# Kernel tuning notes

Measured on AMD Instinct MI355X. Metric: run time of the kernel, lower is better.

The kernel has to match this reference:

```python
import jax, jax.numpy as jnp
from jax import lax

D_MODEL = 1024
BATCH = 2
SEQ = 8192
DEPTH = 1

HEAD_DIM = 64
N_RWKV_HEADS = 8
RWKV_WIDTH = N_RWKV_HEADS * HEAD_DIM
DECAY_LORA = 64
AAA_LORA = 64
GATE_LORA = 128
GN_EPS = 64e-5
N_Q_HEADS = 8
N_KV_HEADS = 2
Q_PER_KV = N_Q_HEADS // N_KV_HEADS
ATTN_WIDTH = N_Q_HEADS * HEAD_DIM
KV_WIDTH = N_KV_HEADS * HEAD_DIM
WINDOW = 128
BLOCK = 128
RWKV_COLS = 3 * RWKV_WIDTH + DECAY_LORA + AAA_LORA + GATE_LORA
ATTN_COLS = ATTN_WIDTH + 2 * KV_WIDTH
IN_COLS = RWKV_COLS + ATTN_COLS
MIX_WIDTH = RWKV_WIDTH + ATTN_WIDTH
D_FF = 2816
NORM_EPS = 1e-5


def rms_norm(x, g):
    xf = x.astype(jnp.float32)
    y = xf * lax.rsqrt(jnp.mean(xf * xf, axis=-1, keepdims=True) + NORM_EPS)
    return (y * g.astype(jnp.float32)).astype(x.dtype)


def swiglu(x, w_gate, w_up, w_down):
    return (jax.nn.silu(x @ w_gate) * (x @ w_up)) @ w_down


def rwkv7_time_mix(p, shift_mix, w0, w2, a0, a2, g2, k_k, k_a, r_k, ln_w, ln_b):
    f32 = jnp.float32
    B, S, _ = p.shape
    H, N = N_RWKV_HEADS, HEAD_DIM
    p = p.astype(f32)
    p_prev = jnp.pad(p, ((0, 0), (1, 0), (0, 0)))[:, :-1]
    p = p + (p_prev - p) * shift_mix.astype(f32)
    cuts = [RWKV_WIDTH, 2 * RWKV_WIDTH, 3 * RWKV_WIDTH,
            3 * RWKV_WIDTH + DECAY_LORA, 3 * RWKV_WIDTH + DECAY_LORA + AAA_LORA]
    r, k, v, w_lo, a_lo, g_lo = jnp.split(p, cuts, axis=-1)
    w = -jax.nn.softplus(-(w0.astype(f32) + jnp.tanh(w_lo) @ w2.astype(f32))) - 0.5
    a = jax.nn.sigmoid(a0.astype(f32) + a_lo @ a2.astype(f32))
    g = jax.nn.sigmoid(g_lo) @ g2.astype(f32)
    kk = (k * k_k.astype(f32)).reshape(B, S, H, N)
    kk = kk / jnp.maximum(jnp.sqrt(jnp.sum(kk * kk, axis=-1, keepdims=True)), 1e-12)
    k = k * (1.0 + (a - 1.0) * k_a.astype(f32))
    rh, kh, vh, ah = [t.reshape(B, S, H, N) for t in (r, k, v, a)]
    decay = jnp.exp(-jnp.exp(w)).reshape(B, S, H, N)
    bh = kk * ah

    def step(state, inp):
        r_t, w_t, k_t, v_t, kk_t, b_t = inp
        sa = jnp.einsum('bhvk,bhk->bhv', state, -kk_t)
        state = (state * w_t[:, :, None, :] + sa[..., None] * b_t[:, :, None, :]
                 + v_t[..., None] * k_t[:, :, None, :])
        return state, jnp.einsum('bhvk,bhk->bhv', state, r_t)

    seq_first = lambda t: jnp.moveaxis(t, 1, 0)
    s0 = jnp.zeros((B, H, N, N), f32)
    _, o = lax.scan(step, s0, tuple(seq_first(t) for t in (rh, decay, kh, vh, kk, bh)))
    o = jnp.moveaxis(o, 0, 1)
    mu = jnp.mean(o, axis=-1, keepdims=True)
    var = jnp.mean(jnp.square(o - mu), axis=-1, keepdims=True)
    o = ((o - mu) * lax.rsqrt(var + GN_EPS)).reshape(B, S, RWKV_WIDTH)
    o = o * ln_w.astype(f32) + ln_b.astype(f32)
    bonus = jnp.sum(rh * kh * r_k.astype(f32), axis=-1, keepdims=True) * vh
    return (o + bonus.reshape(B, S, RWKV_WIDTH)) * g


def sliding_window_sink_attention(q, k, v, sinks):
    f32 = jnp.float32
    B, S, _ = q.shape
    nb = S // BLOCK
    qb = q.astype(f32).reshape(B, nb, BLOCK, N_KV_HEADS, Q_PER_KV, HEAD_DIM)
    kb = k.astype(f32).reshape(B, nb, BLOCK, N_KV_HEADS, HEAD_DIM)
    vb = v.astype(f32).reshape(B, nb, BLOCK, N_KV_HEADS, HEAD_DIM)

    def with_prev_block(t):
        prev = jnp.pad(t, ((0, 0), (1, 0), (0, 0), (0, 0), (0, 0)))[:, :-1]
        return jnp.concatenate([prev, t], axis=2)

    kb, vb = with_prev_block(kb), with_prev_block(vb)
    scores = jnp.einsum('bnqhgd,bnkhd->bnhgqk', qb, kb) * (HEAD_DIM ** -0.5)
    qi = jnp.arange(BLOCK)[:, None]
    kj = jnp.arange(2 * BLOCK)[None, :]
    dist = qi + BLOCK - kj
    band = (dist >= 0) & (dist < WINDOW)
    valid = band[None] & ((jnp.arange(nb)[:, None, None] > 0) | (kj[None] >= BLOCK))
    scores = jnp.where(valid[None, :, None, None], scores, -jnp.inf)
    sink = jnp.broadcast_to(sinks.astype(f32).reshape(N_KV_HEADS, Q_PER_KV, 1, 1),
                            scores.shape[:-1] + (1,))
    probs = jax.nn.softmax(jnp.concatenate([scores, sink], axis=-1), axis=-1)[..., :-1]
    out = jnp.einsum('bnhgqk,bnkhd->bnqhgd', probs, vb)
    return out.reshape(B, S, ATTN_WIDTH)


def setup_inputs(seed: int = 0) -> dict:
    key = jax.random.key(seed)
    ks = jax.random.split(key, 26)
    L, D, F, R = DEPTH, D_MODEL, D_FF, RWKV_WIDTH
    nrm = lambda i, shape, scale: scale * jax.random.normal(ks[i], shape, jnp.float32)
    chan = jnp.arange(R, dtype=jnp.float32) / (R - 1)
    w0_base = -5.5 + 5.0 * chan ** 0.85
    return {
        'x': nrm(0, (BATCH, SEQ, D), 1.0),
        'norm_ffn1': 1.0 + nrm(1, (L, D), 0.01),
        'ffn1_gate': nrm(2, (L, D, F), D ** -0.5),
        'ffn1_up': nrm(3, (L, D, F), D ** -0.5),
        'ffn1_down': nrm(4, (L, F, D), F ** -0.5),
        'norm_mix': 1.0 + nrm(5, (L, D), 0.01),
        'w_in': nrm(6, (L, D, IN_COLS), D ** -0.5),
        'b_in_attn': nrm(7, (L, ATTN_COLS), 0.01),
        'rwkv_shift_mix': jax.random.uniform(ks[8], (L, RWKV_COLS), jnp.float32),
        'rwkv_w0': w0_base[None, :] + nrm(9, (L, R), 0.1),
        'rwkv_w2': nrm(10, (L, DECAY_LORA, R), 0.1 * DECAY_LORA ** -0.5),
        'rwkv_a0': nrm(11, (L, R), 0.1),
        'rwkv_a2': nrm(12, (L, AAA_LORA, R), AAA_LORA ** -0.5),
        'rwkv_g2': nrm(13, (L, GATE_LORA, R), GATE_LORA ** -0.5),
        'rwkv_k_k': 0.85 + nrm(14, (L, R), 0.05),
        'rwkv_k_a': 1.0 + nrm(15, (L, R), 0.05),
        'rwkv_r_k': nrm(16, (L, N_RWKV_HEADS, HEAD_DIM), 0.1),
        'rwkv_ln_w': 1.0 + nrm(17, (L, R), 0.01),
        'rwkv_ln_b': nrm(18, (L, R), 0.01),
        'attn_sinks': nrm(19, (L, N_Q_HEADS), 1.0),
        'w_out': nrm(20, (L, MIX_WIDTH, D), 0.5 * MIX_WIDTH ** -0.5),
        'norm_ffn2': 1.0 + nrm(21, (L, D), 0.01),
        'ffn2_gate': nrm(22, (L, D, F), D ** -0.5),
        'ffn2_up': nrm(23, (L, D, F), D ** -0.5),
        'ffn2_down': nrm(24, (L, F, D), F ** -0.5),
        'norm_final': 1.0 + nrm(25, (D,), 0.01),
    }


def reference(x, norm_ffn1, ffn1_gate, ffn1_up, ffn1_down, norm_mix, w_in, b_in_attn,
              rwkv_shift_mix, rwkv_w0, rwkv_w2, rwkv_a0, rwkv_a2, rwkv_g2, rwkv_k_k, rwkv_k_a,
              rwkv_r_k, rwkv_ln_w, rwkv_ln_b, attn_sinks, w_out, norm_ffn2, ffn2_gate, ffn2_up,
              ffn2_down, norm_final):
    for l in range(DEPTH):
        h = rms_norm(x, norm_ffn1[l])
        x = x + 0.5 * swiglu(h, ffn1_gate[l], ffn1_up[l], ffn1_down[l])
        h = rms_norm(x, norm_mix[l])
        p = h @ w_in[l]
        p_rwkv = p[..., :RWKV_COLS]
        p_attn = p[..., RWKV_COLS:] + b_in_attn[l]
        q, k, v = jnp.split(p_attn, [ATTN_WIDTH, ATTN_WIDTH + KV_WIDTH], axis=-1)
        o_rwkv = rwkv7_time_mix(p_rwkv, rwkv_shift_mix[l], rwkv_w0[l], rwkv_w2[l], rwkv_a0[l],
                                rwkv_a2[l], rwkv_g2[l], rwkv_k_k[l], rwkv_k_a[l], rwkv_r_k[l],
                                rwkv_ln_w[l], rwkv_ln_b[l])
        o_attn = sliding_window_sink_attention(q, k, v, attn_sinks[l])
        mixed = jnp.concatenate([o_rwkv.astype(x.dtype), o_attn.astype(x.dtype)], axis=-1)
        x = x + mixed @ w_out[l]
        h = rms_norm(x, norm_ffn2[l])
        x = x + 0.5 * swiglu(h, ffn2_gate[l], ffn2_up[l], ffn2_down[l])
    return rms_norm(x, norm_final)
```

## Files before the change

### kernel.hip

```cpp
#include <hip/hip_runtime.h>
#include <hip/hip_cooperative_groups.h>
#include <cstdio>
#include <cstdint>
namespace cg = cooperative_groups;
namespace pg8 {
#define PG8_LAS __attribute__((address_space(3)))
typedef unsigned short bf16_t;
typedef short bf16x8 __attribute__((ext_vector_type(8)));
typedef float f32x4 __attribute__((ext_vector_type(4)));
typedef unsigned u32x4 __attribute__((ext_vector_type(4)));
constexpr int BM = 256, BK = 64, HALF = 128, HTB = HALF * BK * 2  , STAGE_BYTES = 8 * HTB, NXCD = 8, WGM = 8;

__host__ __device__ __forceinline__ int lds_byte(int r, int c) { const int st = (r >> 4) * 2 + (c >> 5), rr = r & 15, cc = c & 31, ob = rr * 64 + cc * 2; return st * 1024 + (ob ^ (((ob >> 9) & 1) << 5)); }
__host__ __device__ __forceinline__ void stage_rc(int b, int& R, int& C) { const int st = b / 1024, sb = b % 1024, swz = sb ^ (((sb >> 9) & 1) << 5); R = (st >> 1) * 16 + swz / 64; C = (st & 1) * 32 + (swz % 64) / 2; }
__host__ __device__ __forceinline__ int perm32(int rho) { const int n = rho >> 4, i = rho & 15; return 8 * (i >> 2) + 4 * n + (i & 3); }

struct Unit { int pm, pn; };
struct Gemm { const bf16_t* A; const bf16_t* Bt; int M, N, K; };

struct StaticOrder {
    int nM, nN, nwg, G, c;
    __host__ __device__ void init(int M, int N, int G_, int c_) { nM = M / BM; nN = N / BM; nwg = nM * nN; G = G_; c = c_; }
    __host__ __device__ bool next(int i, Unit& u) const {
        const long L = (long)i * G + c; if (L >= nwg) return false;
// ... 232 lines not shown

#define LAS __attribute__((address_space(3)))
typedef unsigned short bf16;
typedef unsigned v4u __attribute__((ext_vector_type(4)));
typedef unsigned v2u __attribute__((ext_vector_type(2)));
typedef float f32x4 __attribute__((ext_vector_type(4)));
typedef float f32x2 __attribute__((ext_vector_type(2)));
typedef short bf16x8 __attribute__((ext_vector_type(8)));
using pg8::cvt_pk_bf16;
__device__ __forceinline__ float bflo(unsigned u) { return __uint_as_float(u << 16); }
__device__ __forceinline__ float bfhi(unsigned u) { return __uint_as_float(u & 0xffff0000u); }
template <int CTRL> __device__ __forceinline__ float dpp_mov(float x) { return __builtin_bit_cast(float, __builtin_amdgcn_update_dpp(0, __builtin_bit_cast(int, x), CTRL, 0xF, 0xF, true)); }
__device__ __forceinline__ float sum16(float x) { x += dpp_mov<0xB1>(x); x += dpp_mov<0x4E>(x); x += dpp_mov<0x141>(x); x += dpp_mov<0x140>(x); return x; }
__device__ __forceinline__ float max16(float x) { x = fmaxf(x, dpp_mov<0xB1>(x)); x = fmaxf(x, dpp_mov<0x4E>(x)); x = fmaxf(x, dpp_mov<0x141>(x)); x = fmaxf(x, dpp_mov<0x140>(x)); return x; }
__device__ __forceinline__ float sum8(float x) { x += dpp_mov<0xB1>(x); x += dpp_mov<0x4E>(x); x += dpp_mov<0x141>(x); return x; }
__device__ __forceinline__ float wave_sum(float v) {
#pragma unroll
    for (int o = 1; o < 64; o <<= 1) v += __shfl_xor(v, o);
    return v;
}

__device__ __forceinline__ int lane_id() { return (int)__builtin_amdgcn_mbcnt_hi(~0u, __builtin_amdgcn_mbcnt_lo(~0u, 0u)); }
#define TIDX ((wave << 6) | lane_id())
struct Params {
    const float* in[26]; float* out; unsigned char* ws; int ph_lo, ph_hi;
};


#define GAS __attribute__((address_space(1)))
__device__ __forceinline__ const float* inp(int i) {
    const __attribute__((address_space(4))) char* ka = (const __attribute__((address_space(4))) char*)__builtin_amdgcn_kernarg_segment_ptr();
    int off = i * 8; asm volatile("" : "+s"(off));
    const float* q = *(const float* const __attribute__((address_space(4)))*)(ka + off);
    return (const float*)(const GAS float*)q;
}

__device__ __forceinline__ void conv_item(const float* W, int K, int N, const float* sc, bf16* WT, int k0, int n0, int drow0, float* scr, int lane) {
#pragma unroll 8
    for (int i = 0; i < 32; ++i) { const int kk = 2 * i + (lane >> 5); float v = W[(size_t)(k0 + kk) * N + n0 + (lane & 31)]; if (sc) v *= sc[k0 + kk]; scr[kk * 33 + (lane & 31)] = v; }
    __builtin_amdgcn_fence(__ATOMIC_RELEASE, "wavefront"); asm volatile("s_waitcnt lgkmcnt(0)" ::: "memory");
    const int c = lane & 7;
#pragma unroll
    for (int j = 0; j < 4; ++j) { const int n = (lane >> 3) + 8 * j; const float* s = scr + (8 * c) * 33 + n;
        v4u o; o.x = cvt_pk_bf16(s[0 * 33], s[1 * 33]); o.y = cvt_pk_bf16(s[2 * 33], s[3 * 33]); o.z = cvt_pk_bf16(s[4 * 33], s[5 * 33]); o.w = cvt_pk_bf16(s[6 * 33], s[7 * 33]);
        *(v4u*)(WT + (size_t)(drow0 + n) * K + k0 + 8 * c) = o; }
    asm volatile("s_waitcnt lgkmcnt(0)" ::: "memory");
}
__device__ __forceinline__ void conv_plain(const float* W, int K, int N, const float* sc, bf16* WT, int item, float* scr, int lane) {
    const int nblk = N / 32, kb = item / nblk, nb = item % nblk; conv_item(W, K, N, sc, WT, 64 * kb, 32 * nb, 32 * nb, scr, lane);
}
__device__ __forceinline__ void conv_gu(const float* W, const float* sc, bf16* WT, int item, int up, float* scr, int lane) {
    const int nblk = FF / 32, kb = item / nblk, nb = item % nblk, n0 = 32 * nb; conv_item(W, DM, FF, sc, WT, 64 * kb, n0, (n0 >> 7) * 256 + up * 128 + (n0 & 127), scr, lane);
}
__device__ __forceinline__ void p0_prologue(const Params& p, unsigned char* lds, int wave, int lane) {
    float* scr = (float*)(lds + wave * 16384);
    unsigned char* ws = p.ws;
    const int gw = blockIdx.x * NWAVES + wave, NGW = gridDim.x * NWAVES;
    constexpr int I_GU = (DM / 64) * (FF / 32), I_DN = (FF / 64) * (DM / 32), I_IN = (DM / 64) * (NIN / 32), I_OUT = (DM / 64) * (DM / 32);
    constexpr int NITEMS = 4 * I_GU + 2 * I_DN + I_IN + I_OUT;
    for (int it = gw; it < NITEMS; it += NGW) {
        int r = it;
        if (r < I_GU) { conv_gu(inp(2), inp(1), (bf16*)(ws + WS_WGU1), r, 0, scr, lane); continue; } r -= I_GU;
        if (r < I_GU) { conv_gu(inp(3), inp(1), (bf16*)(ws + WS_WGU1), r, 1, scr, lane); continue; } r -= I_GU;
        if (r < I_DN) { conv_plain(inp(4), FF, DM, nullptr, (bf16*)(ws + WS_WD1), r, scr, lane); continue; } r -= I_DN;
        if (r < I_IN) { conv_plain(inp(6), DM, NIN, inp(5), (bf16*)(ws + WS_WIN), r, scr, lane); continue; } r -= I_IN;
        if (r < I_OUT) { conv_plain(inp(20), DM, DM, nullptr, (bf16*)(ws + WS_WOUT), r, scr, lane); continue; } r -= I_OUT;
        if (r < I_GU) { conv_gu(inp(22), inp(21), (bf16*)(ws + WS_WGU2), r, 0, scr, lane); continue; } r -= I_GU;
        if (r < I_GU) { conv_gu(inp(23), inp(21), (bf16*)(ws + WS_WGU2), r, 1, scr, lane); continue; } r -= I_GU;
        conv_plain(inp(24), FF, DM, nullptr, (bf16*)(ws + WS_WD2), r, scr, lane);
    }
    { bf16* WL = (bf16*)(ws + WS_WL); const float* w2 = inp(10); const float* a2 = inp(12); const float* g2 = inp(13);
      for (int idx = (blockIdx.x * NTHR + TIDX); idx < 1536 * 128; idx += gridDim.x * NTHR) {
          const int n = idx >> 7, k = (idx & 127) * 2; float v0 = 0.f, v1 = 0.f;
          if (n < 512) { if (k < 64) { v0 = w2[k * 512 + n]; v1 = w2[(k + 1) * 512 + n]; } }
          else if (n < 1024) { if (k >= 64 && k < 128) { v0 = a2[(k - 64) * 512 + n - 512]; v1 = a2[(k - 63) * 512 + n - 512]; } }
          else { if (k >= 128) { v0 = g2[(k - 128) * 512 + n - 1024]; v1 = g2[(k - 127) * 512 + n - 1024]; } }
          *(unsigned*)(WL + (size_t)n * 256 + k) = cvt_pk_bf16(v0, v1); } }
    { const float* x = inp(0); bf16* XB = (bf16*)(ws + WS_XB); float* ss0 = (float*)(ws + WS_SS);
      for (int m = gw; m < M; m += NGW) { const f32x4* xr = (const f32x4*)(x + (size_t)m * DM) + lane; float s = 0.f; f32x4 v[4];
#pragma unroll
          for (int j = 0; j < 4; ++j) { v[j] = xr[64 * j]; s += (v[j][0] * v[j][0] + v[j][1] * v[j][1]) + (v[j][2] * v[j][2] + v[j][3] * v[j][3]); }
          s = wave_sum(s);
          v2u* o8 = (v2u*)(XB + (size_t)m * DM) + lane;
#pragma unroll
          for (int j = 0; j < 4; ++j) { v2u w; w.x = cvt_pk_bf16(v[j][0], v[j][1]); w.y = cvt_pk_bf16(v[j][2], v[j][3]); o8[64 * j] = w; }
          if (lane < 16) ss0[(size_t)m * 16 + lane] = (lane == 0) ? s : 0.f; } }
}

__device__ __forceinline__ void r1_phase(const Params& p, int wave) {
    const bf16* P = (const bf16*)(p.ws + WS_BIG); bf16* LIN = (bf16*)(p.ws + WS_LIN); const float* mix = inp(8);
    for (int idx = blockIdx.x * NTHR + TIDX; idx < M * 32; idx += gridDim.x * NTHR) {
        const int row = idx >> 5, g8 = idx & 31, col = 1536 + 8 * g8; const bool hp = (row & (SEQ - 1)) != 0;
        const v4u c = *(const v4u*)(P + (size_t)row * NIN + col); v4u q = (v4u){0u, 0u, 0u, 0u}; if (hp) q = *(const v4u*)(P + (size_t)(row - 1) * NIN + col);
        const f32x4 m0 = *(const f32x4*)(mix + col), m1 = *(const f32x4*)(mix + col + 4);
        float x[8];
#pragma unroll
        for (int e = 0; e < 4; ++e) { const float c0 = bflo(c[e]), c1 = bfhi(c[e]), q0 = bflo(q[e]), q1 = bfhi(q[e]); const float ma = (e < 2) ? m0[2 * e] : m1[2 * e - 4], mb = (e < 2) ? m0[2 * e + 1] : m1[2 * e - 3];
            x[2 * e] = c0 + (q0 - c0) * ma; x[2 * e + 1] = c1 + (q1 - c1) * mb; }
        if (g8 < 8) {
#pragma unroll
            for (int e = 0; e < 8; ++e) x[e] = tanhf(x[e]);
        } else if (g8 >= 16) {
#pragma unroll
            for (int e = 0; e < 8; ++e) x[e] = 1.0f / (1.0f + expf(-x[e]));
        }
        v4u o; o.x = cvt_pk_bf16(x[0], x[1]); o.y = cvt_pk_bf16(x[2], x[3]); o.z = cvt_pk_bf16(x[4], x[5]); o.w = cvt_pk_bf16(x[6], x[7]);
        *(v4u*)(LIN + (size_t)row * 256 + 8 * g8) = o;
    }
}

constexpr int SC_W = 0, SC_B = 1, SC_K = 2, SC_KK = 3, SC_V = 4, SC_R = 5, SC_O = 6, SC_BC = 7;
template <bool P3> __device__ __forceinline__ void scan_load(const Params& p, float* sm, int b, int h, int t0, int wave) {
    const int tid = TIDX, tt = tid >> 3, c8 = (tid & 7) * 8, hc = h * 64 + c8;
    const bf16* P = (const bf16*)(p.ws + WS_BIG); const float* DEC = (const float*)(p.ws + WS_DEC); const bf16* AA = (const bf16*)(p.ws + WS_AA);
    const float* mix = inp(8); const float* k_k = inp(14); const float* k_a = inp(15); const float* r_k = inp(16);
    const int gr = b * SEQ + t0 + tt; const bool hp = (t0 + tt) > 0;
    const bf16* prow = P + (size_t)gr * NIN + hc;
    float r[8], k[8], v[8];
#define SHIFT_LOAD(dst, off) do { const v4u c_ = *(const v4u*)(prow + (off)); v4u q_ = (v4u){0u, 0u, 0u, 0u}; if (hp) q_ = *(const v4u*)(prow + (off) - NIN); \
        const f32x4 m0_ = *(const f32x4*)(mix + hc + (off)), m1_ = *(const f32x4*)(mix + hc + (off) + 4); \
        _Pragma("unroll") for (int e = 0; e < 4; ++e) { const float c0 = bflo(c_[e]), c1 = bfhi(c_[e]), q0 = bflo(q_[e]), q1 = bfhi(q_[e]); const float ma = (e < 2) ? m0_[2 * e] : m1_[2 * e - 4], mb = (e < 2) ? m0_[2 * e + 1] : m1_[2 * e - 3]; \
            dst[2 * e] = c0 + (q0 - c0) * ma; dst[2 * e + 1] = c1 + (q1 - c1) * mb; } } while (0)
    SHIFT_LOAD(k, 512); SHIFT_LOAD(v, 1024);
    if (P3) SHIFT_LOAD(r, 0);
#undef SHIFT_LOAD
    const f32x4 d0 = *(const f32x4*)(DEC + (size_t)gr * RW + hc), d1 = *(const f32x4*)(DEC + (size_t)gr * RW + hc + 4);
    const v4u av = *(const v4u*)(AA + (size_t)gr * RW + hc);
    const f32x4 kk0 = *(const f32x4*)(k_k + hc), kk1 = *(const f32x4*)(k_k + hc + 4), ka0 = *(const f32x4*)(k_a + hc), ka1 = *(const f32x4*)(k_a + hc + 4);
    float a[8], kk[8], kp[8], bb[8]; float ssq = 0.f;
#pragma unroll
    for (int e = 0; e < 4; ++e) { a[2 * e] = bflo(av[e]); a[2 * e + 1] = bfhi(av[e]); }
#pragma unroll
    for (int e = 0; e < 8; ++e) { const float kkw = (e < 4) ? kk0[e] : kk1[e - 4], kaw = (e < 4) ? ka0[e] : ka1[e - 4];
        kk[e] = k[e] * kkw; ssq += kk[e] * kk[e]; kp[e] = k[e] * (1.0f + (a[e] - 1.0f) * kaw); }
    ssq = sum8(ssq);
    const float inv = 1.0f / fmaxf(sqrtf(ssq), 1e-12f);
#pragma unroll
    for (int e = 0; e < 8; ++e) { kk[e] *= inv; bb[e] = kk[e] * a[e]; }
    float* base = sm + tt * 64 + c8;
    *(f32x4*)(base + SC_W * 4096) = d0; *(f32x4*)(base + SC_W * 4096 + 4) = d1;
    *(f32x4*)(base + SC_B * 4096) = (f32x4){bb[0], bb[1], bb[2], bb[3]}; *(f32x4*)(base + SC_B * 4096 + 4) = (f32x4){bb[4], bb[5], bb[6], bb[7]};
    *(f32x4*)(base + SC_K * 4096) = (f32x4){kp[0], kp[1], kp[2], kp[3]}; *(f32x4*)(base + SC_K * 4096 + 4) = (f32x4){kp[4], kp[5], kp[6], kp[7]};
    *(f32x4*)(base + SC_KK * 4096) = (f32x4){kk[0], kk[1], kk[2], kk[3]}; *(f32x4*)(base + SC_KK * 4096 + 4) = (f32x4){kk[4], kk[5], kk[6], kk[7]};
    *(f32x4*)(base + SC_V * 4096) = (f32x4){v[0], v[1], v[2], v[3]}; *(f32x4*)(base + SC_V * 4096 + 4) = (f32x4){v[4], v[5], v[6], v[7]};
    if (P3) {
        *(f32x4*)(base + SC_R * 4096) = (f32x4){r[0], r[1], r[2], r[3]}; *(f32x4*)(base + SC_R * 4096 + 4) = (f32x4){r[4], r[5], r[6], r[7]};
        const f32x4 rk0 = *(const f32x4*)(r_k + hc), rk1 = *(const f32x4*)(r_k + hc + 4); float bc = 0.f;
#pragma unroll
        for (int e = 0; e < 8; ++e) bc += r[e] * kp[e] * ((e < 4) ? rk0[e] : rk1[e - 4]);
        bc = sum8(bc);
        if ((tid & 7) == 0) sm[SC_BC * 4096 + tt] = bc;
    }
}
template <int RPL, bool WITH_O, bool REAL> __device__ __forceinline__ void scan_run(const float* sm, float (&S)[RPL][4], int cs, int rowbase) {
#pragma unroll 2
    for (int t = 0; t < 64; ++t) {
        const float* st = sm + t * 64 + 4 * cs;
        const f32x4 w4 = *(const f32x4*)(st + SC_W * 4096), b4 = *(const f32x4*)(st + SC_B * 4096), k4 = *(const f32x4*)(st + SC_K * 4096), kk4 = *(const f32x4*)(st + SC_KK * 4096);
        f32x4 r4 = (f32x4){0.f, 0.f, 0.f, 0.f}; if (WITH_O) r4 = *(const f32x4*)(st + SC_R * 4096);
        float vv[RPL];
#pragma unroll
        for (int j = 0; j < RPL; ++j) vv[j] = REAL ? sm[SC_V * 4096 + t * 64 + rowbase + j] : 0.f;
        float oo[RPL];
#pragma unroll
        for (int j = 0; j < RPL; ++j) {
            float sa = (S[j][0] * kk4[0] + S[j][1] * kk4[1]) + (S[j][2] * kk4[2] + S[j][3] * kk4[3]);
            sa = sum16(sa);
#pragma unroll
            for (int c = 0; c < 4; ++c) S[j][c] = S[j][c] * w4[c] + (vv[j] * k4[c] - sa * b4[c]);
            if (WITH_O) { float o = (S[j][0] * r4[0] + S[j][1] * r4[1]) + (S[j][2] * r4[2] + S[j][3] * r4[3]); oo[j] = sum16(o); }
        }
        if (WITH_O) { if (cs == 0) {
#pragma unroll
            for (int j = 0; j < RPL; ++j) ((float*)sm)[SC_O * 4096 + t * 64 + rowbase + j] = oo[j]; } }
    }
}
__device__ __forceinline__ void scan_pass1(const Params& p, float* sm, int wave, int lane) {
    float* PST = (float*)(p.ws + WS_PST); float* LST = (float*)(p.ws + WS_LST);
    const int cs = lane & 15, rg = lane >> 4; const bool real = wave < 4; const int rowbase = (wave & 3) * 16 + rg * 4;
    constexpr int NU = BATCH * (NCH - 1) * 8;
    for (int u = blockIdx.x; u < NU; u += gridDim.x) {
        const int h = u & 7, bc = u >> 3, c = bc % (NCH - 1), b = bc / (NCH - 1);
        float S[4][4];
#pragma unroll
        for (int j = 0; j < 4; ++j)
#pragma unroll
            for (int e = 0; e < 4; ++e) S[j][e] = (!real && (rowbase + j == 4 * cs + e)) ? 1.0f : 0.0f;
        for (int sub = 0; sub < 2; ++sub) {
            __syncthreads();
            scan_load<false>(p, sm, b, h, c * CH + sub * 64, wave);
            __syncthreads();
            if (real) scan_run<4, false, true>(sm, S, cs, rowbase); else scan_run<4, false, false>(sm, S, cs, rowbase);
        }
        float* dst = (real ? LST : PST) + ((size_t)((b * NCH + c) * 8 + h)) * 4096 + rowbase * 64 + 4 * cs;
#pragma unroll
        for (int j = 0; j < 4; ++j) *(f32x4*)(dst + j * 64) = (f32x4){S[j][0], S[j][1], S[j][2], S[j][3]};
    }
}
__device__ __forceinline__ void scan_pass2(const Params& p, float* sm, int wave) {
    const float* PST = (const float*)(p.ws + WS_PST); float* LST = (float*)(p.ws + WS_LST);
    const int lane = lane_id(), tid = (wave << 6) | lane, vb = (blockIdx.x & 7) * (gridDim.x >> 3) + (blockIdx.x >> 3);
    if (vb >= 128) return;
    const int chain = vb >> 3, row = (vb & 7) * 8 + wave, b = chain >> 3, h = chain & 7;
    float* Pb = sm; float* Sw = sm + 8192 + wave * 64;
    constexpr int NS = NCH - 1;
#define UOFF(c) ((size_t)((b * NCH + (c)) * 8 + h) * 4096)
#define LDP(X0, X1, LX, c) do { X0 = *(const f32x4*)(PST + UOFF(c) + tid * 8); X1 = *(const f32x4*)(PST + UOFF(c) + tid * 8 + 4); LX = LST[UOFF(c) + row * 64 + lane]; } while (0)
    f32x4 A0, A1, B0, B1, C0, C1; float LA = 0.f, LB = 0.f, LC = 0.f, Lcur;
    __syncthreads();
    LDP(A0, A1, LA, 0);
    *(f32x4*)(Pb + tid * 8) = A0; *(f32x4*)(Pb + tid * 8 + 4) = A1; Lcur = LA;
    Sw[lane] = 0.f;
    LDP(B0, B1, LB, 1); LDP(C0, C1, LC, 2); LDP(A0, A1, LA, 3);
    __syncthreads();
#define P2STEP(c, X0, X1, LX) do { float Lnx = 0.f; \
        if ((c) + 1 < NS) { float* Pn = Pb + (((c) + 1) & 1) * 4096; *(f32x4*)(Pn + tid * 8) = X0; *(f32x4*)(Pn + tid * 8 + 4) = X1; Lnx = LX; } \
        if ((c) + 4 < NS) LDP(X0, X1, LX, (c) + 4); \
        const float* Pc = Pb + ((c) & 1) * 4096 + lane; float a0 = 0.f, a1 = 0.f, a2 = 0.f, a3 = 0.f; \
        _Pragma("unroll") for (int i = 0; i < 64; i += 4) { const f32x4 s4 = *(const f32x4*)(Sw + i); \
            a0 += s4[0] * Pc[(i + 0) * 64]; a1 += s4[1] * Pc[(i + 1) * 64]; a2 += s4[2] * Pc[(i + 2) * 64]; a3 += s4[3] * Pc[(i + 3) * 64]; } \
        const float sn = ((a0 + a1) + (a2 + a3)) + Lcur; LST[UOFF(c) + row * 64 + lane] = sn; Sw[lane] = sn; Lcur = Lnx; \
        __syncthreads(); } while (0)
    for (int c = 0; c < NS; c += 3) { P2STEP(c, B0, B1, LB); P2STEP(c + 1, C0, C1, LC); P2STEP(c + 2, A0, A1, LA); }
    static_assert(NS % 3 == 0, "pass 2 is unrolled by 3");
#undef P2STEP
#undef LDP
#undef UOFF
}
__device__ __forceinline__ void scan_pass3(const Params& p, float* sm, int wave, int lane) {
    const float* LST = (const float*)(p.ws + WS_LST); const bf16* GG = (const bf16*)(p.ws + WS_GG); bf16* MIX = (bf16*)(p.ws + WS_MIX);
    const float* ln_w = inp(17); const float* ln_b = inp(18);
    const int tid = TIDX, cs = lane & 15, rg = lane >> 4, rowbase = wave * 8 + rg * 2;
    constexpr int NU = BATCH * NCH * 8;
    for (int u = blockIdx.x; u < NU; u += gridDim.x) {
        const int h = u & 7, bc = u >> 3, c = bc % NCH, b = bc / NCH;
        float S[2][4];
        if (c > 0) { const float* src = LST + ((size_t)((b * NCH + c - 1) * 8 + h)) * 4096 + rowbase * 64 + 4 * cs;
#pragma unroll
            for (int j = 0; j < 2; ++j) { const f32x4 s4 = *(const f32x4*)(src + j * 64); S[j][0] = s4[0]; S[j][1] = s4[1]; S[j][2] = s4[2]; S[j][3] = s4[3]; } }
        else {
#pragma unroll
            for (int j = 0; j < 2; ++j) { S[j][0] = 0.f; S[j][1] = 0.f; S[j][2] = 0.f; S[j][3] = 0.f; } }
        for (int sub = 0; sub < 2; ++sub) {
            __syncthreads();
            scan_load<true>(p, sm, b, h, c * CH + sub * 64, wave);
            __syncthreads();
            scan_run<2, true, true>(sm, S, cs, rowbase);
            __syncthreads();
            const int tt = tid >> 3, c8 = (tid & 7) * 8, hc = h * 64 + c8; const int gr = b * SEQ + c * CH + sub * 64 + tt;
            const f32x4 o0 = *(const f32x4*)(sm + SC_O * 4096 + tt * 64 + c8), o1 = *(const f32x4*)(sm + SC_O * 4096 + tt * 64 + c8 + 4);
            const f32x4 v0 = *(const f32x4*)(sm + SC_V * 4096 + tt * 64 + c8), v1 = *(const f32x4*)(sm + SC_V * 4096 + tt * 64 + c8 + 4);
            const float bcv = sm[SC_BC * 4096 + tt];
            float mu = ((o0[0] + o0[1]) + (o0[2] + o0[3])) + ((o1[0] + o1[1]) + (o1[2] + o1[3])); mu = sum8(mu) * (1.0f / 64.0f);
            const f32x4 e0 = o0 - mu, e1 = o1 - mu;
            float var = ((e0[0] * e0[0] + e0[1] * e0[1]) + (e0[2] * e0[2] + e0[3] * e0[3])) + ((e1[0] * e1[0] + e1[1] * e1[1]) + (e1[2] * e1[2] + e1[3] * e1[3])); var = sum8(var) * (1.0f / 64.0f);
            const float rs = 1.0f / sqrtf(var + 64e-5f);
            const f32x4 lw0 = *(const f32x4*)(ln_w + hc), lw1 = *(const f32x4*)(ln_w + hc + 4), lb0 = *(const f32x4*)(ln_b + hc), lb1 = *(const f32x4*)(ln_b + hc + 4);
            const v4u gv = *(const v4u*)(GG + (size_t)gr * RW + hc);
            f32x4 y0 = (e0 * rs) * lw0 + lb0 + v0 * bcv, y1 = (e1 * rs) * lw1 + lb1 + v1 * bcv;
            y0[0] *= bflo(gv[0]); y0[1] *= bfhi(gv[0]); y0[2] *= bflo(gv[1]); y0[3] *= bfhi(gv[1]); y1[0] *= bflo(gv[2]); y1[1] *= bfhi(gv[2]); y1[2] *= bflo(gv[3]); y1[3] *= bfhi(gv[3]);
            v4u w; w.x = cvt_pk_bf16(y0[0], y0[1]); w.y = cvt_pk_bf16(y0[2], y0[3]); w.z = cvt_pk_bf16(y1[0], y1[1]); w.w = cvt_pk_bf16(y1[2], y1[3]);
            *(v4u*)(MIX + (size_t)gr * DM + hc) = w;
        }
    }
}

constexpr int AT_KS = 0, AT_VT = 256 * 72 * 2, AT_PS = AT_VT + 64 * 280 * 2, AT_PSW = 16 * 168 * 2;
__device__ __forceinline__ void attn_phase(const Params& p, unsigned char* lds, int wave, int lane) {
    const bf16* P = (const bf16*)(p.ws + WS_BIG); bf16* MIX = (bf16*)(p.ws + WS_MIX); const float* sinks = inp(19);
    const int tid = TIDX; bf16* Ks = (bf16*)(lds + AT_KS); bf16* Vt = (bf16*)(lds + AT_VT); bf16* Ps = (bf16*)(lds + AT_PS + wave * AT_PSW);
    const int fr = lane & 15, fq = lane >> 4;
    for (int u = blockIdx.x; u < BATCH * 64 * 2; u += gridDim.x) {
        const int g = u & 1, qb = (u >> 1) & 63, b = u >> 7, q0 = qb * 128;
        __syncthreads();
        { const int key = tid >> 1, half = tid & 1; const bool valid = (qb > 0) || (key >= 128);
          const bf16* src = P + (size_t)(b * SEQ + q0 - 128 + key) * NIN + 1792 + 512 + g * 64 + half * 32;
#pragma unroll
          for (int i = 0; i < 4; ++i) { v4u kx = (v4u){0u, 0u, 0u, 0u}, vx = kx; if (valid) { kx = *(const v4u*)(src + 8 * i); vx = *(const v4u*)(src + 128 + 8 * i); }
              *(v4u*)(Ks + key * 72 + half * 32 + 8 * i) = kx;
#pragma unroll
              for (int e = 0; e < 4; ++e) { const int d = half * 32 + 8 * i + 2 * e; Vt[d * 280 + key] = (bf16)(vx[e] & 0xffffu); Vt[(d + 1) * 280 + key] = (bf16)(vx[e] >> 16); } }
          if (tid < 64 * 3) { const int d = tid / 3, part = tid % 3; *(v4u*)(Vt + d * 280 + 256 + 8 * part) = (v4u){0u, 0u, 0u, 0u}; } }
        __syncthreads();
        for (int hq4 = 0; hq4 < 4; ++hq4) {
            const int hq = g * 4 + hq4; const float sink = sinks[hq];
            const bf16* qp = P + (size_t)(b * SEQ + q0 + 16 * wave + fr) * NIN + 1792 + hq * 64 + 8 * fq;
            const bf16x8 qa0 = *(const bf16x8*)qp, qa1 = *(const bf16x8*)(qp + 32);
            f32x4 sc[9]; float mx[4] = {-1e30f, -1e30f, -1e30f, -1e30f};
#pragma unroll
            for (int nt = 0; nt < 9; ++nt) { const int jt = 16 * (wave + nt); const bf16* kp = Ks + (jt + fr) * 72 + 8 * fq;
                const bf16x8 kb0 = *(const bf16x8*)kp, kb1 = *(const bf16x8*)(kp + 32);
                f32x4 a = (f32x4){0.f, 0.f, 0.f, 0.f}; a = __builtin_amdgcn_mfma_f32_16x16x32_bf16(qa0, kb0, a, 0, 0, 0); a = __builtin_amdgcn_mfma_f32_16x16x32_bf16(qa1, kb1, a, 0, 0, 0);
                const int j = jt + fr;
#pragma unroll
                for (int r = 0; r < 4; ++r) { const int i = 16 * wave + 4 * fq + r, dist = i + 128 - j; const bool ok = (dist >= 0) && (dist < 128) && ((qb > 0) || (j >= 128));
                    a[r] = ok ? a[r] * 0.125f : -1e30f; mx[r] = fmaxf(mx[r], a[r]); }
                sc[nt] = a; }
            float sm_[4];
#pragma unroll
            for (int r = 0; r < 4; ++r) { mx[r] = fmaxf(max16(mx[r]), sink); sm_[r] = 0.f; }
#pragma unroll
            for (int nt = 0; nt < 9; ++nt) {
#pragma unroll
                for (int r = 0; r < 4; ++r) { const float e = __expf(sc[nt][r] - mx[r]); sm_[r] += e; Ps[(4 * fq + r) * 168 + nt * 16 + fr] = (bf16)(cvt_pk_bf16(e, 0.f) & 0xffffu); } }
#pragma unroll
            for (int r = 0; r < 4; ++r) { Ps[(4 * fq + r) * 168 + 144 + fr] = 0; sm_[r] = 1.0f / (sum16(sm_[r]) + __expf(sink - mx[r])); }
            __builtin_amdgcn_fence(__ATOMIC_RELEASE, "wavefront"); asm volatile("s_waitcnt lgkmcnt(0)" ::: "memory");
            f32x4 o[4];
#pragma unroll
            for (int dt = 0; dt < 4; ++dt) o[dt] = (f32x4){0.f, 0.f, 0.f, 0.f};
#pragma unroll
            for (int ks = 0; ks < 5; ++ks) { const bf16x8 pa = *(const bf16x8*)(Ps + fr * 168 + ks * 32 + 8 * fq);
#pragma unroll
                for (int dt = 0; dt < 4; ++dt) { const bf16x8 vb = *(const bf16x8*)(Vt + (dt * 16 + fr) * 280 + 16 * wave + ks * 32 + 8 * fq);
                    o[dt] = __builtin_amdgcn_mfma_f32_16x16x32_bf16(pa, vb, o[dt], 0, 0, 0); } }
            bf16* op = MIX + (size_t)(b * SEQ + q0 + 16 * wave + 4 * fq) * DM + 512 + hq * 64 + fr;
#pragma unroll
            for (int r = 0; r < 4; ++r)
#pragma unroll
                for (int dt = 0; dt < 4; ++dt) op[(size_t)r * DM + dt * 16] = (bf16)(cvt_pk_bf16(o[dt][r] * sm_[r], 0.f) & 0xffffu);
            asm volatile("s_waitcnt lgkmcnt(0)" ::: "memory");
        }
    }
}

__device__ __forceinline__ void final_norm(const Params& p, int wave, int lane) {
    const float* ss3 = (const float*)(p.ws + WS_SS) + (size_t)3 * M * 16; const float* gf = inp(25);
    const int gw = blockIdx.x * NWAVES + wave, NGW = gridDim.x * NWAVES;
    f32x4 gfv[4];
#pragma unroll
    for (int j = 0; j < 4; ++j) gfv[j] = ((const f32x4*)gf)[lane + 64 * j];
    for (int m = gw; m < M; m += NGW) { const float rs = pg8::row_rstd(ss3, m); f32x4* xr = (f32x4*)(p.out + (size_t)m * DM) + lane;
#pragma unroll
        for (int j = 0; j < 4; ++j) { const f32x4 v = xr[64 * j]; xr[64 * j] = v * rs * gfv[j]; } }
}


__device__ __forceinline__ void grid_bar(unsigned* ctr, unsigned target, int wave) {
    asm volatile("s_waitcnt vmcnt(0)" ::: "memory");
    __syncthreads();
    if (TIDX == 0) {
        __builtin_amdgcn_fence(__ATOMIC_RELEASE, "agent");
        asm volatile("s_waitcnt vmcnt(0)" ::: "memory");
        __hip_atomic_fetch_add(ctr, 1u, __ATOMIC_RELAXED, __HIP_MEMORY_SCOPE_AGENT);
        while (__hip_atomic_load(ctr, __ATOMIC_RELAXED, __HIP_MEMORY_SCOPE_AGENT) < target) __builtin_amdgcn_s_sleep(1);
        __builtin_amdgcn_fence(__ATOMIC_ACQUIRE, "agent");
        asm volatile("s_waitcnt vmcnt(0)" ::: "memory");
    }
    __syncthreads();
}

constexpr int LDS_BYTES = 147456;
constexpr int NPHASE = 12;
#ifndef DUPMASK
#define DUPMASK 0
#endif
__global__ void __launch_bounds__(NTHR, 2) hymba_fwd(Params p) {
    extern __shared__ __attribute__((aligned(16))) unsigned char lds[];
    cg::grid_group grid = cg::this_grid();
    const int wave = __builtin_amdgcn_readfirstlane((int)threadIdx.x >> 6); const int lane = lane_id(); const int tid = (wave << 6) | lane;
    unsigned char* ws = p.ws;
    PG8_LAS unsigned char* lds3 = (PG8_LAS unsigned char*)lds;
    float* ss = (float*)(ws + WS_SS);
    bf16* XB = (bf16*)(ws + WS_XB); bf16* ACT = (bf16*)(ws + WS_BIG); bf16* PB = (bf16*)(ws + WS_BIG);
    const int lo = p.ph_lo, hi = p.ph_hi;
#define IN(k) (lo <= (k) && (k) < hi)
#define REP(k) for (int rep_ = 0; rep_ < 1 + ((DUPMASK >> (k)) & 1); ++rep_)
#define SEAM(k) do { if (IN(k) && IN((k) + 1)) { ++nbar; grid_bar(bctr, nbar * gridDim.x, wave); } } while (0)
    unsigned* bctr = (unsigned*)(ws + WS_CTL); unsigned nbar = 0;
    if (IN(0)) REP(0) { p0_prologue(p, lds, wave, lane_id()); }
    if (blockIdx.x == 0 && wave == 0 && lane_id() == 0) __hip_atomic_store(bctr, 0u, __ATOMIC_RELAXED, __HIP_MEMORY_SCOPE_AGENT);
    grid.sync();
    if (IN(1)) REP(1) { pg8::Gemm g{XB, (const bf16*)(ws + WS_WGU1), M, 2 * FF, DM}; pg8::StaticOrder S; S.init(M, 2 * FF, gridDim.x, blockIdx.x);
        pg8::EpiSwiGLU E{ACT, ss, FF}; pg8::gemm_phase<pg8::EpiSwiGLU, pg8::StaticOrder, true, true>(lds3, g, S, E, wave); } SEAM(1);
    if (IN(2)) REP(2) { pg8::Gemm g{ACT, (const bf16*)(ws + WS_WD1), M, DM, FF}; pg8::StaticOrder S; S.init(M, DM, gridDim.x, blockIdx.x);
        pg8::EpiRes E{inp(0), p.out, XB, ss + (size_t)M * 16, 0.5f}; pg8::gemm_phase<pg8::EpiRes, pg8::StaticOrder, true, true>(lds3, g, S, E, wave); } SEAM(2);
    if (IN(3)) REP(3) { pg8::Gemm g{XB, (const bf16*)(ws + WS_WIN), M, NIN, DM}; pg8::StaticOrder S; S.init(M, NIN, gridDim.x, blockIdx.x);
        pg8::EpiWin E{PB, ss + (size_t)M * 16, inp(7), 1792, NIN}; pg8::gemm_phase<pg8::EpiWin, pg8::StaticOrder, true, true>(lds3, g, S, E, wave); } SEAM(3);
    if (IN(4)) REP(4) { r1_phase(p, wave); } SEAM(4);
    if (IN(5)) REP(5) { pg8::Gemm g{(const bf16*)(ws + WS_LIN), (const bf16*)(ws + WS_WL), M, 1536, 256}; pg8::StaticOrder S; S.init(M, 1536, gridDim.x, blockIdx.x);
        pg8::EpiLora E{(float*)(ws + WS_DEC), (bf16*)(ws + WS_AA), (bf16*)(ws + WS_GG), inp(9), inp(11)}; pg8::gemm_phase<pg8::EpiLora, pg8::StaticOrder, true, true>(lds3, g, S, E, wave); } SEAM(5);
    if (IN(6)) REP(6) { scan_pass1(p, (float*)lds, wave, lane_id()); attn_phase(p, lds, wave, lane_id()); } SEAM(6);
    if (IN(7)) REP(7) { scan_pass2(p, (float*)lds, wave); } SEAM(7);
    if (IN(8)) REP(8) { scan_pass3(p, (float*)lds, wave, lane_id()); __syncthreads(); } SEAM(8);
    if (IN(9)) REP(9) { pg8::Gemm g{(const bf16*)(ws + WS_MIX), (const bf16*)(ws + WS_WOUT), M, DM, DM}; pg8::StaticOrder S; S.init(M, DM, gridDim.x, blockIdx.x);
        pg8::EpiRes E{p.out, p.out, XB, ss + (size_t)2 * M * 16, 1.0f}; pg8::gemm_phase<pg8::EpiRes, pg8::StaticOrder, true, true>(lds3, g, S, E, wave); } SEAM(9);
    if (IN(10)) REP(10) { pg8::Gemm g{XB, (const bf16*)(ws + WS_WGU2), M, 2 * FF, DM}; pg8::StaticOrder S; S.init(M, 2 * FF, gridDim.x, blockIdx.x);
        pg8::EpiSwiGLU E{ACT, ss + (size_t)2 * M * 16, FF}; pg8::gemm_phase<pg8::EpiSwiGLU, pg8::StaticOrder, true, true>(lds3, g, S, E, wave); } SEAM(10);
    if (IN(11)) REP(11) { pg8::Gemm g{ACT, (const bf16*)(ws + WS_WD2), M, DM, FF}; pg8::StaticOrder S; S.init(M, DM, gridDim.x, blockIdx.x);
        pg8::EpiRes E{p.out, p.out, nullptr, ss + (size_t)3 * M * 16, 0.5f}; pg8::gemm_phase<pg8::EpiRes, pg8::StaticOrder, true, true>(lds3, g, S, E, wave); } SEAM(11);
    if (IN(12)) REP(12) { final_norm(p, wave, lane_id()); }
#undef IN
#undef SEAM
}

extern "C" void kernel_launch(void* const* d_in, const int* in_sizes, int n_in, void* d_out, int out_size, void* d_ws, size_t ws_size, hipStream_t stream) {
    static int grid = 0;
    if (grid == 0) {
        if (n_in != 26 || out_size != M * DM || ws_size < WS_END) { fprintf(stderr, "kernel_launch: unexpected sizes n_in %d out %d ws %zu\n", n_in, out_size, ws_size); grid = -1; return; }
        int dev = 0, cus = 0, per_cu = 0;
        hipGetDevice(&dev); hipDeviceGetAttribute(&cus, hipDeviceAttributeMultiprocessorCount, dev);
        hipFuncSetAttribute((const void*)hymba_fwd, hipFuncAttributeMaxDynamicSharedMemorySize, LDS_BYTES);
        hipOccupancyMaxActiveBlocksPerMultiprocessor(&per_cu, (const void*)hymba_fwd, NTHR, LDS_BYTES);
        (void)hipGetLastError();
        if (per_cu < 1) per_cu = 1;
        grid = cus * per_cu; if (grid > 256) grid = 256;
        if (grid != 256) fprintf(stderr, "kernel_launch: grid %d (cus %d per_cu %d), kernel assumes 256\n", grid, cus, per_cu);
    }
    if (grid < 0) return;
    Params p{};
    for (int i = 0; i < 26; ++i) p.in[i] = (const float*)d_in[i];
    p.out = (float*)d_out; p.ws = (unsigned char*)d_ws; p.ph_lo = 0; p.ph_hi = NPHASE + 1;
    void* args[] = {&p};
    hipError_t e = hipLaunchCooperativeKernel((const void*)hymba_fwd, dim3(grid), dim3(NTHR), args, LDS_BYTES, stream);
    if (e != hipSuccess) fprintf(stderr, "cooperative launch failed: %s (grid %d)\n", hipGetErrorString(e), grid);
}
```

Measured before the change: 1.516 ms.

## Use hierarchical per-XCD grid barrier and packed f32x2 math in RWKV scan

Replaces the flat atomic-counter grid barrier with a two-level barrier: blocks first count in per-XCD counters, then one leader per XCD joins a top-level counter and releases its local group through a generation word. This is meant to cut contention on a single global atomic across all blocks. The scan inner loop is also rewritten to use f32x2 vectors so the compiler can emit packed FMA instructions, and it skips the k and v loads for the identity-propagation waves. The new barrier adds spin-timeout logic and more workspace words, and it relies on reading the XCC id from a hardware register.

```diff
diff --git a/kernel.hip b/kernel.hip
--- a/kernel.hip
+++ b/kernel.hip
@@ -408,23 +408,32 @@
         if ((tid & 7) == 0) sm[SC_BC * 4096 + tt] = bc;
     }
 }
-template <int RPL, bool WITH_O, bool REAL> __device__ __forceinline__ void scan_run(const float* sm, float (&S)[RPL][4], int cs, int rowbase) {
+#define LO2(v) __builtin_shufflevector(v, v, 0, 1)
+#define HI2(v) __builtin_shufflevector(v, v, 2, 3)
+template <int RPL, bool WITH_O, bool REAL> __device__ __forceinline__ void scan_run(const float* sm, f32x2 (&S)[RPL][2], int cs, int rowbase) {
 #pragma unroll 2
     for (int t = 0; t < 64; ++t) {
         const float* st = sm + t * 64 + 4 * cs;
-        const f32x4 w4 = *(const f32x4*)(st + SC_W * 4096), b4 = *(const f32x4*)(st + SC_B * 4096), k4 = *(const f32x4*)(st + SC_K * 4096), kk4 = *(const f32x4*)(st + SC_KK * 4096);
-        f32x4 r4 = (f32x4){0.f, 0.f, 0.f, 0.f}; if (WITH_O) r4 = *(const f32x4*)(st + SC_R * 4096);
+        const f32x4 w4 = *(const f32x4*)(st + SC_W * 4096), b4 = *(const f32x4*)(st + SC_B * 4096), kk4 = *(const f32x4*)(st + SC_KK * 4096);
+        const f32x2 w01 = LO2(w4), w23 = HI2(w4), b01 = LO2(b4), b23 = HI2(b4), kk01 = LO2(kk4), kk23 = HI2(kk4);
+        f32x2 k01 = (f32x2){0.f, 0.f}, k23 = k01, r01 = k01, r23 = k01;
+        if (REAL) { const f32x4 k4 = *(const f32x4*)(st + SC_K * 4096); k01 = LO2(k4); k23 = HI2(k4); }
+        if (WITH_O) { const f32x4 r4 = *(const f32x4*)(st + SC_R * 4096); r01 = LO2(r4); r23 = HI2(r4); }
         float vv[RPL];
-#pragma unroll
-        for (int j = 0; j < RPL; ++j) vv[j] = REAL ? sm[SC_V * 4096 + t * 64 + rowbase + j] : 0.f;
+        if (REAL) {
+            if (RPL == 4) { const f32x4 v4 = *(const f32x4*)(sm + SC_V * 4096 + t * 64 + rowbase); vv[0] = v4[0]; vv[1] = v4[1]; vv[RPL - 2] = v4[2]; vv[RPL - 1] = v4[3]; }
+            else { const f32x2 v2 = *(const f32x2*)(sm + SC_V * 4096 + t * 64 + rowbase); vv[0] = v2[0]; vv[RPL - 1] = v2[1]; }
+        }
         float oo[RPL];
 #pragma unroll
         for (int j = 0; j < RPL; ++j) {
-            float sa = (S[j][0] * kk4[0] + S[j][1] * kk4[1]) + (S[j][2] * kk4[2] + S[j][3] * kk4[3]);
-            sa = sum16(sa);
-#pragma unroll
-            for (int c = 0; c < 4; ++c) S[j][c] = S[j][c] * w4[c] + (vv[j] * k4[c] - sa * b4[c]);
-            if (WITH_O) { float o = (S[j][0] * r4[0] + S[j][1] * r4[1]) + (S[j][2] * r4[2] + S[j][3] * r4[3]); oo[j] = sum16(o); }
+            f32x2 pp = S[j][0] * kk01; pp = S[j][1] * kk23 + pp;
+            const float nsa = -sum16(pp[0] + pp[1]);
+            const f32x2 nsa2 = (f32x2){nsa, nsa};
+            f32x2 t01 = nsa2 * b01, t23 = nsa2 * b23;
+            if (REAL) { const f32x2 v2 = (f32x2){vv[j], vv[j]}; t01 = v2 * k01 + t01; t23 = v2 * k23 + t23; }
+            S[j][0] = S[j][0] * w01 + t01; S[j][1] = S[j][1] * w23 + t23;
+            if (WITH_O) { f32x2 qq = S[j][0] * r01; qq = S[j][1] * r23 + qq; oo[j] = sum16(qq[0] + qq[1]); }
         }
         if (WITH_O) { if (cs == 0) {
 #pragma unroll
@@ -437,11 +446,11 @@
     constexpr int NU = BATCH * (NCH - 1) * 8;
     for (int u = blockIdx.x; u < NU; u += gridDim.x) {
         const int h = u & 7, bc = u >> 3, c = bc % (NCH - 1), b = bc / (NCH - 1);
-        float S[4][4];
+        f32x2 S[4][2];
 #pragma unroll
         for (int j = 0; j < 4; ++j)
 #pragma unroll
-            for (int e = 0; e < 4; ++e) S[j][e] = (!real && (rowbase + j == 4 * cs + e)) ? 1.0f : 0.0f;
+            for (int e = 0; e < 4; ++e) S[j][e >> 1][e & 1] = (!real && (rowbase + j == 4 * cs + e)) ? 1.0f : 0.0f;
         for (int sub = 0; sub < 2; ++sub) {
             __syncthreads();
             scan_load<false>(p, sm, b, h, c * CH + sub * 64, wave);
@@ -450,7 +459,7 @@
         }
         float* dst = (real ? LST : PST) + ((size_t)((b * NCH + c) * 8 + h)) * 4096 + rowbase * 64 + 4 * cs;
 #pragma unroll
-        for (int j = 0; j < 4; ++j) *(f32x4*)(dst + j * 64) = (f32x4){S[j][0], S[j][1], S[j][2], S[j][3]};
+        for (int j = 0; j < 4; ++j) *(f32x4*)(dst + j * 64) = (f32x4){S[j][0][0], S[j][0][1], S[j][1][0], S[j][1][1]};
     }
 }
 __device__ __forceinline__ void scan_pass2(const Params& p, float* sm, int wave) {
@@ -490,13 +499,13 @@
     constexpr int NU = BATCH * NCH * 8;
     for (int u = blockIdx.x; u < NU; u += gridDim.x) {
         const int h = u & 7, bc = u >> 3, c = bc % NCH, b = bc / NCH;
-        float S[2][4];
+        f32x2 S[2][2];
         if (c > 0) { const float* src = LST + ((size_t)((b * NCH + c - 1) * 8 + h)) * 4096 + rowbase * 64 + 4 * cs;
 #pragma unroll
-            for (int j = 0; j < 2; ++j) { const f32x4 s4 = *(const f32x4*)(src + j * 64); S[j][0] = s4[0]; S[j][1] = s4[1]; S[j][2] = s4[2]; S[j][3] = s4[3]; } }
+            for (int j = 0; j < 2; ++j) { const f32x4 s4 = *(const f32x4*)(src + j * 64); S[j][0] = LO2(s4); S[j][1] = HI2(s4); } }
         else {
 #pragma unroll
-            for (int j = 0; j < 2; ++j) { S[j][0] = 0.f; S[j][1] = 0.f; S[j][2] = 0.f; S[j][3] = 0.f; } }
+            for (int j = 0; j < 2; ++j) { S[j][0] = (f32x2){0.f, 0.f}; S[j][1] = (f32x2){0.f, 0.f}; } }
         for (int sub = 0; sub < 2; ++sub) {
             __syncthreads();
             scan_load<true>(p, sm, b, h, c * CH + sub * 64, wave);
@@ -592,16 +601,70 @@
 }
 
 
-__device__ __forceinline__ void grid_bar(unsigned* ctr, unsigned target, int wave) {
+#define XB_TMO      128
+#define XB_XCNT(j)  (256  + 64 * (j))
+#define XB_XSUB(j)  (1280 + 64 * (j))
+#define XB_XGEN(j)  (2304 + 64 * (j))
+#define XB_TOP      3328
+#define XB_TOPGEN   3392
+#define XCD_BAR_WORDS 3456
+#define XB_SPIN_CAP (1u << 18)
+
+__device__ __forceinline__ unsigned xb_ld(unsigned* p)              { return __hip_atomic_load(p, __ATOMIC_RELAXED, __HIP_MEMORY_SCOPE_AGENT); }
+__device__ __forceinline__ unsigned xb_add(unsigned* p, unsigned v) { return __hip_atomic_fetch_add(p, v, __ATOMIC_RELAXED, __HIP_MEMORY_SCOPE_AGENT); }
+__device__ __forceinline__ unsigned xb_xcc_id() { return (unsigned)__builtin_amdgcn_s_getreg((3 << 11) | 20) & 0xFu; }
+#define XB_SPIN(cond, bar) do { unsigned _sp = 0; while (cond) { __builtin_amdgcn_s_sleep(1); \
+    if ((++_sp & 255u) == 0u) { if (xb_ld(&(bar)[XB_TMO])) break; if (_sp > XB_SPIN_CAP) { atomicAdd(&(bar)[XB_TMO], 1u); break; } } } } while (0)
+
+struct XcdBarrier {
+    unsigned* bar; unsigned x;
+    volatile LAS unsigned* st; int wave;
+};
+
+__device__ __forceinline__ XcdBarrier xcd_barrier_post(unsigned* bar, volatile LAS unsigned* st, int wave) {
+    XcdBarrier b; b.bar = bar; b.x = xb_xcc_id(); b.st = st; b.wave = wave;
+    if (wave == 0 && lane_id() == 0) (void)xb_add(&bar[XB_XCNT(b.x)], 1u);
+    return b;
+}
+__device__ __forceinline__ void xcd_barrier_complete(unsigned* bar, unsigned x, unsigned& nloc, unsigned& nx) {
+    const unsigned G = gridDim.x * gridDim.y * gridDim.z;
+    unsigned sum, cnt, mine, sp = 0u;
+    for (;;) {
+        sum = 0u; cnt = 0u; mine = 0u;
+#pragma unroll
+        for (unsigned j = 0; j < 16; ++j) { const unsigned c = xb_ld(&bar[XB_XCNT(j)]); sum += c; cnt += (c > 0u) ? 1u : 0u; mine = (j == x) ? c : mine; }
+        if (sum == G) break;
+        __builtin_amdgcn_s_sleep(1);
+        if ((++sp & 255u) == 0u) { if (xb_ld(&bar[XB_TMO])) break; if (sp > XB_SPIN_CAP) { atomicAdd(&bar[XB_TMO], 1u); break; } }
+    }
+    nloc = mine > 0u ? mine : 1u; nx = cnt > 0u ? cnt : 1u;
+}
+
+__device__ __forceinline__ void xcd_barrier(const XcdBarrier& b) {
     asm volatile("s_waitcnt vmcnt(0)" ::: "memory");
     __syncthreads();
-    if (TIDX == 0) {
-        __builtin_amdgcn_fence(__ATOMIC_RELEASE, "agent");
-        asm volatile("s_waitcnt vmcnt(0)" ::: "memory");
-        __hip_atomic_fetch_add(ctr, 1u, __ATOMIC_RELAXED, __HIP_MEMORY_SCOPE_AGENT);
-        while (__hip_atomic_load(ctr, __ATOMIC_RELAXED, __HIP_MEMORY_SCOPE_AGENT) < target) __builtin_amdgcn_s_sleep(1);
-        __builtin_amdgcn_fence(__ATOMIC_ACQUIRE, "agent");
-        asm volatile("s_waitcnt vmcnt(0)" ::: "memory");
+    if (b.wave == 0 && lane_id() == 0) {
+        unsigned* bar = b.bar;
+        __builtin_amdgcn_s_waitcnt(0);
+        unsigned nloc = b.st[0], nx = b.st[1];
+        if (nloc == 0u) { xcd_barrier_complete(bar, b.x, nloc, nx); b.st[0] = nloc; b.st[1] = nx; }
+        const unsigned old = xb_add(&bar[XB_XSUB(b.x)], 1u);
+        const unsigned gen = old / nloc;
+        if (old + 1u == (gen + 1u) * nloc) {
+            __builtin_amdgcn_fence(__ATOMIC_RELEASE, "agent");
+            asm volatile("s_waitcnt vmcnt(0)" ::: "memory");
+            const unsigned og = xb_add(&bar[XB_TOP], 1u);
+            const unsigned tg = og / nx;
+            if (og + 1u == (tg + 1u) * nx) xb_add(&bar[XB_TOPGEN], 1u);
+            else XB_SPIN(xb_ld(&bar[XB_TOPGEN]) == tg, bar);
+            __builtin_amdgcn_fence(__ATOMIC_ACQUIRE, "agent");
+            xb_add(&bar[XB_XGEN(b.x)], 1u);
+            asm volatile("s_waitcnt vmcnt(0)" ::: "memory");
+        } else {
+            XB_SPIN(xb_ld(&bar[XB_XGEN(b.x)]) == gen, bar);
+            __builtin_amdgcn_fence(__ATOMIC_ACQUIRE, "agent");
+            asm volatile("s_waitcnt vmcnt(0)" ::: "memory");
+        }
     }
     __syncthreads();
 }
@@ -622,11 +685,17 @@
     const int lo = p.ph_lo, hi = p.ph_hi;
 #define IN(k) (lo <= (k) && (k) < hi)
 #define REP(k) for (int rep_ = 0; rep_ < 1 + ((DUPMASK >> (k)) & 1); ++rep_)
-#define SEAM(k) do { if (IN(k) && IN((k) + 1)) { ++nbar; grid_bar(bctr, nbar * gridDim.x, wave); } } while (0)
-    unsigned* bctr = (unsigned*)(ws + WS_CTL); unsigned nbar = 0;
+#ifndef DUPBAR
+#define DUPBAR 0
+#endif
+#define SEAM(k) do { if (IN(k) && IN((k) + 1)) { for (int rb_ = 0; rb_ <= DUPBAR; ++rb_) xcd_barrier(xbar); } } while (0)
+    unsigned* bctr = (unsigned*)(ws + WS_CTL);
+    volatile LAS unsigned* misc = (volatile LAS unsigned*)(lds3 + 131072 + 1024);
+    if (wave == 0 && lane < 2) misc[lane] = 0u;
+    if (blockIdx.x == 0) for (int i = tid; i < XCD_BAR_WORDS; i += NTHR) __hip_atomic_store(bctr + i, 0u, __ATOMIC_RELAXED, __HIP_MEMORY_SCOPE_AGENT);
     if (IN(0)) REP(0) { p0_prologue(p, lds, wave, lane_id()); }
-    if (blockIdx.x == 0 && wave == 0 && lane_id() == 0) __hip_atomic_store(bctr, 0u, __ATOMIC_RELAXED, __HIP_MEMORY_SCOPE_AGENT);
     grid.sync();
+    XcdBarrier xbar = xcd_barrier_post(bctr, misc, wave);
     if (IN(1)) REP(1) { pg8::Gemm g{XB, (const bf16*)(ws + WS_WGU1), M, 2 * FF, DM}; pg8::StaticOrder S; S.init(M, 2 * FF, gridDim.x, blockIdx.x);
         pg8::EpiSwiGLU E{ACT, ss, FF}; pg8::gemm_phase<pg8::EpiSwiGLU, pg8::StaticOrder, true, true>(lds3, g, S, E, wave); } SEAM(1);
     if (IN(2)) REP(2) { pg8::Gemm g{ACT, (const bf16*)(ws + WS_WD1), M, DM, FF}; pg8::StaticOrder S; S.init(M, DM, gridDim.x, blockIdx.x);
```

After: 1.348 ms. 1.12x faster.
